# Performance work log

Hardware: AMD Instinct MI355X
Metric: run time of the kernel (lower is better)

The kernel has to match this reference:

```python
import jax, jax.numpy as jnp
from jax import lax
import numpy as np

D_MODEL = 1024
BATCH = 8
SEQ = 2048
DEPTH = 2
DEC_BATCH = 128
DEC_SEQ = 8

N_META = 16
RW_HEADS = 8
RW_HD = 64
D_RW = RW_HEADS * RW_HD
RW_W_LORA = 64
RW_A_LORA = 64
RW_G_LORA = 128
RW_SHIFT_W = 3 * D_RW + RW_W_LORA + RW_A_LORA + RW_G_LORA
RW_GN_EPS = 64e-5
ML_HEADS = 4
ML_HD = 128
D_ML = ML_HEADS * ML_HD
CONV_W = 4
ML_CHUNK = 64
ML_IN_W = 4 * D_ML + 2 * ML_HEADS
ML_GN_EPS = 1e-5
N_IN = RW_SHIFT_W + ML_IN_W + 2 * D_MODEL
D_FF = 4 * D_MODEL
RMS_EPS = 1e-6


F32 = jnp.float32


def _split(a, sizes):
    idx = [int(i) for i in np.cumsum(sizes)[:-1]]
    return jnp.split(a, idx, axis=-1)


def _rms_norm(x, g):
    xf = x.astype(F32)
    y = xf * lax.rsqrt(jnp.mean(xf * xf, axis=-1, keepdims=True) + RMS_EPS)
    return (y * g.astype(F32)).astype(x.dtype)


def _head_norm(x, g, eps):
    mu = jnp.mean(x, axis=-1, keepdims=True)
    xc = x - mu
    var = jnp.mean(xc * xc, axis=-1, keepdims=True)
    return xc * lax.rsqrt(var + eps) * g.astype(F32)


def _rwkv7_step(S, inp):
    r, w, k, v, kk, a = inp
    sa = jnp.einsum('bhvk,bhk->bhv', S, -kk)
    S = S * w[:, :, None, :] + sa[..., None] * (kk * a)[:, :, None, :] + v[..., None] * k[:, :, None, :]
    return S, jnp.einsum('bhvk,bhk->bhv', S, r)


def _rwkv7_branch(z, shift_buf, S0, mu, w0, w_up, a0, a_up, g_up, k_k, k_a, r_k, gn_g, gn_b):
    B, T, _ = z.shape
    z = z.astype(F32)
    prev = jnp.concatenate([shift_buf[:, None].astype(F32), z[:, :-1]], axis=1)
    zs = z + (prev - z) * mu.astype(F32)
    r, k, v, wl, al, gl = _split(zs, [D_RW, D_RW, D_RW, RW_W_LORA, RW_A_LORA, RW_G_LORA])
    w = -jax.nn.softplus(-(w0.astype(F32) + jnp.tanh(wl) @ w_up.astype(F32))) - 0.5
    decay = jnp.exp(-jnp.exp(w))
    a = jax.nn.sigmoid(a0.astype(F32) + al @ a_up.astype(F32))
    g = jax.nn.sigmoid(gl) @ g_up.astype(F32)
    heads = lambda t: t.reshape(B, T, RW_HEADS, RW_HD)
    kk = heads(k * k_k.astype(F32))
    kk = kk * lax.rsqrt(jnp.maximum(jnp.sum(kk * kk, axis=-1, keepdims=True), 1e-24))
    k = k * (1.0 + (a - 1.0) * k_a.astype(F32))
    r, decay, k, v, a = heads(r), heads(decay), heads(k), heads(v), heads(a)
    tm = lambda t: jnp.swapaxes(t, 0, 1)
    S_T, y = lax.scan(_rwkv7_step, S0.astype(F32), (tm(r), tm(decay), tm(k), tm(v), tm(kk), tm(a)))
    y = tm(y)
    y = _head_norm(y, gn_g, RW_GN_EPS) + gn_b.astype(F32)
    y = y + jnp.sum(r * k * r_k.astype(F32), axis=-1, keepdims=True) * v
    y = y.reshape(B, T, D_RW) * g
    return y, z[:, -1], S_T


def _mlstm_chunk(carry, inp):
    C, n, m = carry
    q, k, v, ig, lf = inp
    L = q.shape[1]
    bt = jnp.swapaxes(jnp.cumsum(lf, axis=1), 1, 2)
    igt = jnp.swapaxes(ig, 1, 2)
    causal = jnp.tril(jnp.ones((L, L), dtype=bool))
    dlog = jnp.where(causal, bt[..., :, None] - bt[..., None, :] + igt[..., None, :], -jnp.inf)
    inter = bt + m[..., None]
    m_t = jnp.maximum(inter, jnp.max(dlog, axis=-1))
    A = jnp.exp(dlog - m_t[..., None])
    sc = jnp.exp(inter - m_t)
    aqk = A * jnp.einsum('blhd,bshd->bhls', q, k)
    num = jnp.einsum('bhls,bshd->blhd', aqk, v) + jnp.swapaxes(sc, 1, 2)[..., None] * jnp.einsum('bhvk,blhk->blhv', C, q)
    den = jnp.sum(aqk, axis=-1) + sc * jnp.einsum('bhk,blhk->bhl', n, q)
    denom = jnp.maximum(jnp.abs(den), jnp.exp(-m_t))
    h = num / jnp.swapaxes(denom, 1, 2)[..., None]
    m_new = m_t[..., -1]
    wc = jnp.exp(bt[..., -1:] - bt + igt - m_new[..., None])
    dec = jnp.exp(bt[..., -1] + m - m_new)
    C_new = dec[..., None, None] * C + jnp.einsum('bhs,bshv,bshk->bhvk', wc, v, k)
    n_new = dec[..., None] * n + jnp.einsum('bhs,bshk->bhk', wc, k)
    return (C_new, n_new, m_new), h


def _mlstm_run(state, seqs, chunk):
    B, T = seqs[0].shape[:2]
    nc = T // chunk
    blk = lambda a: jnp.swapaxes(a.reshape((B, nc, chunk) + a.shape[2:]), 0, 1)
    state, h = lax.scan(_mlstm_chunk, state, tuple(blk(a) for a in seqs))
    h = jnp.swapaxes(h, 0, 1).reshape((B, T) + h.shape[3:])
    return state, h


def _mlstm_branch(z, conv_buf, C0, n0, m0, conv_w, conv_b, i_bias, f_bias, gn_g, n_lead, chunk):
    B, T, _ = z.shape
    z = z.astype(F32)
    qk_raw, v, o, ig, fg = _split(z, [2 * D_ML, D_ML, D_ML, ML_HEADS, ML_HEADS])
    xp = jnp.concatenate([conv_buf.astype(F32), qk_raw], axis=1)
    cw = conv_w.astype(F32)
    qk = conv_b.astype(F32) + xp[:, 0:T] * cw[0]
    for j in range(1, CONV_W):
        qk = qk + xp[:, j:j + T] * cw[j]
    qk = jax.nn.silu(qk)
    q, k = jnp.split(qk, 2, axis=-1)
    heads = lambda t: t.reshape(B, T, ML_HEADS, ML_HD)
    q, k, v = heads(q), heads(k) * (ML_HD ** -0.5), heads(v)
    ig = ig + i_bias.astype(F32)
    lf = jax.nn.log_sigmoid(fg + f_bias.astype(F32))
    state = (C0.astype(F32), n0.astype(F32), m0.astype(F32))
    seqs = (q, k, v, ig, lf)
    if n_lead:
        state, h_lead = _mlstm_run(state, tuple(s[:, :n_lead] for s in seqs), n_lead)
        state, h_rest = _mlstm_run(state, tuple(s[:, n_lead:] for s in seqs), chunk)
        h = jnp.concatenate([h_lead, h_rest], axis=1)
    else:
        state, h = _mlstm_run(state, seqs, chunk)
    h = _head_norm(h, gn_g, ML_GN_EPS).reshape(B, T, D_ML) * jax.nn.sigmoid(o)
    return h, xp[:, -(CONV_W - 1):], state


def _layer(x, st, lp, n_lead, chunk):
    S0, sh0, C0, n0, m0, cb0 = st
    u = _rms_norm(x, lp['pre1'])
    z = u @ lp['w_in']
    z_rw, z_ml, z_gate = _split(z, [RW_SHIFT_W, ML_IN_W, 2 * D_MODEL])
    ya, sh1, S1 = _rwkv7_branch(z_rw, sh0, S0, lp['rw_mu'], lp['rw_w0'], lp['rw_w_up'], lp['rw_a0'],
                                lp['rw_a_up'], lp['rw_g_up'], lp['rw_k_k'], lp['rw_k_a'], lp['rw_r_k'],
                                lp['rw_gn_g'], lp['rw_gn_b'])
    yb, cb1, (C1, n1, m1) = _mlstm_branch(z_ml, cb0, C0, n0, m0, lp['ml_conv_w'], lp['ml_conv_b'],
                                          lp['ml_i_bias'], lp['ml_f_bias'], lp['ml_gn_g'], n_lead, chunk)
    ga, gb = jnp.split(jax.nn.sigmoid(z_gate.astype(F32)), 2, axis=-1)
    merged = ga * (ya @ lp['p_a'].astype(F32)) + gb * (yb @ lp['p_b'].astype(F32))
    h = x + _rms_norm(merged.astype(x.dtype) @ lp['w_out'], lp['post1'])
    u2 = _rms_norm(h, lp['pre2'])
    f = jnp.square(jax.nn.relu(u2 @ lp['w_ff_up'])) @ lp['w_ff_down']
    out = h + _rms_norm(f, lp['post2'])
    dt = x.dtype
    return out, (S1.astype(dt), sh1.astype(dt), C1.astype(dt), n1.astype(dt), m1.astype(dt), cb1.astype(dt))


def setup_inputs(seed: int = 0) -> dict:
    key = jax.random.key(seed)
    ks = jax.random.split(key, 40)
    nrm = lambda i, shape, s: jax.random.normal(ks[i], shape, F32) * s
    L = DEPTH
    d = {}
    d['x_prompt'] = nrm(0, (BATCH, SEQ, D_MODEL), 1.0)
    d['x_sample'] = nrm(1, (DEC_BATCH, DEC_SEQ, D_MODEL), 1.0)
    d['state_rwkv_S'] = nrm(2, (L, DEC_BATCH, RW_HEADS, RW_HD, RW_HD), 0.1)
    d['state_rwkv_shift'] = nrm(3, (L, DEC_BATCH, RW_SHIFT_W), 1.0)
    d['state_mlstm_C'] = nrm(4, (L, DEC_BATCH, ML_HEADS, ML_HD, ML_HD), 0.3)
    d['state_mlstm_n'] = nrm(5, (L, DEC_BATCH, ML_HEADS, ML_HD), 0.3)
    d['state_mlstm_m'] = nrm(6, (L, DEC_BATCH, ML_HEADS), 0.5)
    d['state_mlstm_conv'] = nrm(7, (L, DEC_BATCH, CONV_W - 1, 2 * D_ML), 1.0)
    d['meta_tokens'] = nrm(8, (N_META, D_MODEL), 1.0)
    d['w_in'] = nrm(9, (L, D_MODEL, N_IN), D_MODEL ** -0.5)
    d['rw_mu'] = jax.random.uniform(ks[10], (L, RW_SHIFT_W), F32)
    d['rw_w0'] = jax.random.uniform(ks[11], (L, D_RW), F32, -6.0, 1.0)
    d['rw_w_up'] = nrm(12, (L, RW_W_LORA, D_RW), 0.5 * RW_W_LORA ** -0.5)
    d['rw_a0'] = nrm(13, (L, D_RW), 0.5)
    d['rw_a_up'] = nrm(14, (L, RW_A_LORA, D_RW), 0.5 * RW_A_LORA ** -0.5)
    d['rw_g_up'] = nrm(15, (L, RW_G_LORA, D_RW), RW_G_LORA ** -0.5)
    d['rw_k_k'] = 0.85 + nrm(16, (L, D_RW), 0.02)
    d['rw_k_a'] = 1.0 + nrm(17, (L, D_RW), 0.02)
    d['rw_r_k'] = nrm(18, (L, RW_HEADS, RW_HD), 0.1)
    d['rw_gn_g'] = 1.0 + nrm(19, (L, RW_HEADS, RW_HD), 0.02)
    d['rw_gn_b'] = nrm(20, (L, RW_HEADS, RW_HD), 0.02)
    d['ml_conv_w'] = nrm(21, (L, CONV_W, 2 * D_ML), CONV_W ** -0.5)
    d['ml_conv_b'] = nrm(22, (L, 2 * D_ML), 0.01)
    d['ml_i_bias'] = nrm(23, (L, ML_HEADS), 0.1)
    d['ml_f_bias'] = jnp.linspace(3.0, 6.0, ML_HEADS, dtype=F32)[None] + nrm(24, (L, ML_HEADS), 0.1)
    d['ml_gn_g'] = 1.0 + nrm(25, (L, ML_HEADS, ML_HD), 0.02)
    d['p_a'] = nrm(26, (L, D_RW, D_MODEL), D_RW ** -0.5)
    d['p_b'] = nrm(27, (L, D_ML, D_MODEL), D_ML ** -0.5)
    d['w_out'] = nrm(28, (L, D_MODEL, D_MODEL), D_MODEL ** -0.5)
    d['pre1'] = 1.0 + nrm(29, (L, D_MODEL), 0.02)
    d['post1'] = 1.0 + nrm(30, (L, D_MODEL), 0.02)
    d['pre2'] = 1.0 + nrm(31, (L, D_MODEL), 0.02)
    d['post2'] = 1.0 + nrm(32, (L, D_MODEL), 0.02)
    d['w_ff_up'] = nrm(33, (L, D_MODEL, D_FF), D_MODEL ** -0.5)
    d['w_ff_down'] = nrm(34, (L, D_FF, D_MODEL), D_FF ** -0.5)
    return d


def reference(x_prompt, x_sample, state_rwkv_S, state_rwkv_shift, state_mlstm_C, state_mlstm_n,
              state_mlstm_m, state_mlstm_conv, meta_tokens, w_in, rw_mu, rw_w0, rw_w_up, rw_a0, rw_a_up,
              rw_g_up, rw_k_k, rw_k_a, rw_r_k, rw_gn_g, rw_gn_b, ml_conv_w, ml_conv_b, ml_i_bias, ml_f_bias,
              ml_gn_g, p_a, p_b, w_out, pre1, post1, pre2, post2, w_ff_up, w_ff_down):
    B = x_prompt.shape[0]
    dt = x_prompt.dtype
    xp = jnp.concatenate([jnp.broadcast_to(meta_tokens[None].astype(dt), (B, N_META, D_MODEL)), x_prompt], axis=1)
    xs = x_sample
    zero_state = (jnp.zeros((B, RW_HEADS, RW_HD, RW_HD), F32), jnp.zeros((B, RW_SHIFT_W), F32),
                  jnp.zeros((B, ML_HEADS, ML_HD, ML_HD), F32), jnp.zeros((B, ML_HEADS, ML_HD), F32),
                  jnp.zeros((B, ML_HEADS), F32), jnp.zeros((B, CONV_W - 1, 2 * D_ML), F32))
    p_states, s_states = [], []
# ... rest of the reference not shown
```

## Files before the change

kernel.hip:

```cpp
#include <hip/hip_runtime.h>
#include <hip/hip_cooperative_groups.h>
#include <cstdio>
#include <cstdint>
namespace cg = cooperative_groups;

typedef unsigned short bf16;
typedef __attribute__((ext_vector_type(8))) __bf16 b8;
typedef __attribute__((ext_vector_type(16))) float f32x16;
typedef __attribute__((ext_vector_type(4))) float f32x4;

constexpr int MT = 17536;
constexpr int ROW_META = 16384;
constexpr int ROW_S = 16512;
constexpr int ZW = 3840;
constexpr int NIN = 5896;
constexpr int NTHR = 512;

constexpr size_t O_YS = 16777216;
constexpr size_t O_PS = O_YS + 1048576;
constexpr size_t O_PSH = O_PS + 524288;
constexpr size_t O_PC = O_PSH + 28672;
constexpr size_t O_PN = O_PC + 1048576;
constexpr size_t O_PM = O_PN + 8192;
constexpr size_t O_PCV = O_PM + 64;
// ... 156 lines not shown
  bf16* U = (bf16*)(p.ws + OFF_U) + (size_t)row * 1024;
  float acc[8];
#pragma unroll
  for (int j = 0; j < 8; ++j) acc[j] = 0.f;
#pragma unroll
  for (int i = 0; i < 4; ++i) {
    float4 gg = *(const float4*)(g + i * 256 + lane * 4);
    float u0 = x[i].x * r * gg.x, u1 = x[i].y * r * gg.y, u2 = x[i].z * r * gg.z, u3 = x[i].w * r * gg.w;
    uint2 pk; pk.x = pack2(u0, u1); pk.y = pack2(u2, u3);
    *(uint2*)(U + i * 256 + lane * 4) = pk;
    if (gates) {
      float uu[4] = {u0, u1, u2, u3};
#pragma unroll
      for (int j = 0; j < 4; ++j) {
        const float4* w = (const float4*)(win_gate + (size_t)(i * 256 + lane * 4 + j) * NIN);
        float4 w0 = w[0], w1 = w[1];
        acc[0] += uu[j] * w0.x; acc[1] += uu[j] * w0.y; acc[2] += uu[j] * w0.z; acc[3] += uu[j] * w0.w;
        acc[4] += uu[j] * w1.x; acc[5] += uu[j] * w1.y; acc[6] += uu[j] * w1.z; acc[7] += uu[j] * w1.w;
      }
    }
  }
  if (gates) {
#pragma unroll
    for (int j = 0; j < 8; ++j) acc[j] = wave_sum(acc[j]);
    if (lane == 0) {
      float* G = (float*)(p.ws + OFF_G) + (size_t)row * 8;
      *(float4*)G = make_float4(acc[0], acc[1], acc[2], acc[3]);
      *(float4*)(G + 4) = make_float4(acc[4], acc[5], acc[6], acc[7]);
    }
  }
}

__device__ __forceinline__ const float* init_src(const P& p, int row) {
  return row < ROW_META ? p.in[0] + (size_t)row * 1024
       : row < ROW_S ? p.in[8] + (size_t)((row - ROW_META) & 15) * 1024
                     : p.in[1] + (size_t)(row - ROW_S) * 1024;
}
__device__ __forceinline__ void phase_init_rows(const P& p) {
  const int tid_ = tidx(); const int lane = tid_ & 63, wave = tid_ >> 6;
  for (int row = blockIdx.x * 8 + wave; row < MT; row += gridDim.x * 8) {
    const float* src = row < ROW_META ? p.in[0] + (size_t)row * 1024
                     : row < ROW_S ? p.in[8] + (size_t)((row - ROW_META) & 15) * 1024
                                   : p.in[1] + (size_t)(row - ROW_S) * 1024;
    float4 x[4]; load_row(src, lane, x);
    float r = rsqrtf(row_ss(x) * (1.f / 1024.f) + 1e-6f);
    emit_u(p, row, lane, x, r, p.in[29], p.in[9] + 3840, true);
  }
}

__device__ __forceinline__ void phase_post1(const P& p, int l) {
  const int tid_ = tidx(); const int lane = tid_ & 63, wave = tid_ >> 6;
  const bf16* T = (const bf16*)(p.ws + OFF_T);
  const int stride = gridDim.x * 8;
  int row = blockIdx.x * 8 + wave;
  float4 t[4], x[4];
  if (row < MT) { load_row_bf(T + (size_t)row * 1024, lane, t); load_row(l == 0 ? init_src(p, row) : (const float*)xh_row(p, row), lane, x); }
  while (row < MT) {
    const int nrow = row + stride;
    float4 tn[4], xn[4];
    if (nrow < MT) { load_row_bf(T + (size_t)nrow * 1024, lane, tn); load_row(l == 0 ? init_src(p, nrow) : (const float*)xh_row(p, nrow), lane, xn); }
    float* xr = xh_row(p, row);
    float r = rsqrtf(row_ss(t) * (1.f / 1024.f) + 1e-6f);
#pragma unroll
    for (int i = 0; i < 4; ++i) {
      float4 g = *(const float4*)(p.in[30] + l * 1024 + i * 256 + lane * 4);
      x[i].x += t[i].x * r * g.x; x[i].y += t[i].y * r * g.y; x[i].z += t[i].z * r * g.z; x[i].w += t[i].w * r * g.w;
    }
    store_row(xr, lane, x);
    float r2 = rsqrtf(row_ss(x) * (1.f / 1024.f) + 1e-6f);
    emit_u(p, row, lane, x, r2, p.in[31] + l * 1024, nullptr, false);
    if (nrow < MT) {
#pragma unroll
      for (int i = 0; i < 4; ++i) { t[i] = tn[i]; x[i] = xn[i]; }
    }
    row = nrow;
  }
}
__device__ __forceinline__ void phase_post2(const P& p, int l) {
  const int tid_ = tidx(); const int lane = tid_ & 63, wave = tid_ >> 6;
  const bf16* T = (const bf16*)(p.ws + OFF_T);
  const int stride = gridDim.x * 8;
  int row = blockIdx.x * 8 + wave;
  float4 t[4], x[4];
  if (row < MT) { load_row_bf(T + (size_t)row * 1024, lane, t); load_row(xh_row(p, row), lane, x); }
  while (row < MT) {
    const int nrow = row + stride;
    float4 tn[4], xn[4];
    if (nrow < MT) { load_row_bf(T + (size_t)nrow * 1024, lane, tn); load_row(xh_row(p, nrow), lane, xn); }
    float* xr = xh_row(p, row);
    float r = rsqrtf(row_ss(t) * (1.f / 1024.f) + 1e-6f);
#pragma unroll
    for (int i = 0; i < 4; ++i) {
      float4 g = *(const float4*)(p.in[32] + l * 1024 + i * 256 + lane * 4);
      x[i].x += t[i].x * r * g.x; x[i].y += t[i].y * r * g.y; x[i].z += t[i].z * r * g.z; x[i].w += t[i].w * r * g.w;
    }
    store_row(xr, lane, x);
    if (l == 0) {
      float r2 = rsqrtf(row_ss(x) * (1.f / 1024.f) + 1e-6f);
      emit_u(p, row, lane, x, r2, p.in[29] + 1024, p.in[9] + (size_t)1024 * NIN + 3840, true);
    }
    if (nrow < MT) {
#pragma unroll
      for (int i = 0; i < 4; ++i) { t[i] = tn[i]; x[i] = xn[i]; }
    }
    row = nrow;
  }
}

namespace pg8 {
#define PG8_LAS __attribute__((address_space(3)))
typedef short bf16x8 __attribute__((ext_vector_type(8)));
typedef unsigned u32x4 __attribute__((ext_vector_type(4)));
constexpr int BM = 256, BK = 64, HALF = 128, HTB = HALF * BK * 2, STAGE_BYTES = 8 * HTB, NXCD = 8, WGM = 8;
__device__ __forceinline__ int lds_byte(int r, int c) { const int st = (r >> 4) * 2 + (c >> 5), rr = r & 15, cc = c & 31, ob = rr * 64 + cc * 2; return st * 1024 + (ob ^ (((ob >> 9) & 1) << 5)); }
__device__ __forceinline__ void stage_rc(int b, int& R, int& C) { const int st = b / 1024, sb = b % 1024, swz = sb ^ (((sb >> 9) & 1) << 5); R = (st >> 1) * 16 + swz / 64; C = (st & 1) * 32 + (swz % 64) / 2; }
__device__ __forceinline__ int perm32(int rho) { const int n = rho >> 4, i = rho & 15; return 8 * (i >> 2) + 4 * n + (i & 3); }
struct Unit { int pm, pn; };
struct Gemm { const bf16* A; const bf16* Bt; int K; };
struct StaticOrder {
  int nM, nN, nwg, G, c;
  __device__ void init(int M, int N, int G_, int c_) { nM = M / BM; nN = N / BM; nwg = nM * nN; G = G_; c = c_; }
  __device__ bool next(int i, Unit& u) const {
    const long L = (long)i * G + c; if (L >= nwg) return false;
    int wgid = (int)L; { const int q = nwg / NXCD, r = nwg % NXCD, xcd = wgid % NXCD, off = wgid / NXCD; wgid = (xcd < r ? xcd * (q + 1) : r * (q + 1) + (xcd - r) * q) + off; }
    const int nig = WGM * nN, gid = wgid / nig, fm = gid * WGM, gsz = (nM - fm) < WGM ? (nM - fm) : WGM;
    u.pm = fm + ((wgid % nig) % gsz); u.pn = (wgid % nig) / gsz; return true;
  }
  __device__ __forceinline__ void a_ready(const Unit&) const {}
  __device__ __forceinline__ void done(const Unit&) const {}
};
struct DoneOrder : StaticOrder {
  unsigned* ready;
  __device__ __forceinline__ void done(const Unit& u) const {
    asm volatile("s_waitcnt vmcnt(0)" ::: "memory");
    if ((threadIdx.x & 63) == 0) __hip_atomic_fetch_add(ready + 64 * u.pm, 1u, __ATOMIC_RELAXED, __HIP_MEMORY_SCOPE_AGENT);
  }
};
struct WaitOrder : StaticOrder {
  const unsigned* ready; unsigned need;
  __device__ __forceinline__ void a_ready(const Unit& u) const {
    if (threadIdx.x < 64) {
      unsigned polls = 0;
      while ((unsigned)__builtin_amdgcn_readfirstlane(__hip_atomic_load(ready + 64 * u.pm, __ATOMIC_RELAXED, __HIP_MEMORY_SCOPE_AGENT)) < need) {
        __builtin_amdgcn_s_sleep(2);
        if (++polls > (1u << 21)) break;
      }
      __builtin_amdgcn_fence(__ATOMIC_ACQUIRE, "agent");
      asm volatile("s_waitcnt vmcnt(0)" ::: "memory");
    }
    asm volatile("" ::: "memory"); __builtin_amdgcn_s_barrier(); asm volatile("" ::: "memory");
  }
};
struct UpOrder {
  int G, c, h; unsigned* ready;
  __device__ bool next(int i, Unit& u) const {
    int L;
    if (h < 0 || h > G / 2) { L = c + G * i; if (L >= 552) return false; }
    else if (c < h) { if (i > 0) return false; L = 552 - h + c; }
    else { L = (c - h) + (G - h) * i; if (L >= 552 - h) return false; }
    u.pm = L >> 3; u.pn = L & 7; return true;
  }
  __device__ __forceinline__ void a_ready(const Unit&) const {}
  __device__ __forceinline__ void done(const Unit& u) const {
    asm volatile("s_waitcnt vmcnt(0)" ::: "memory");
    if ((threadIdx.x & 63) == 0) __hip_atomic_fetch_add(ready + 64 * u.pm, 1u, __ATOMIC_RELAXED, __HIP_MEMORY_SCOPE_AGENT);
  }
};
struct DownOrder {
  int G, c, h; const unsigned* ready; unsigned need;
  __device__ bool next(int i, Unit& u) const {
    int L;
// ... 161 lines not shown
          if (ACT == 3) {
            const uint4 old = *(const uint4*)(rowp + bj * HALF);
            float f[8]; unpack8(old, f);
#pragma unroll
            for (int j = 0; j < 4; ++j) { v0[j] += f[j]; v1[j] += f[4 + j]; }
          }
          if (ACT == 2) {
            const uint4 old = *(const uint4*)(rowp + bj * HALF);
            float f[8]; unpack8(old, f);
#pragma unroll
            for (int j = 0; j < 4; ++j) { v0[j] = sigmoidf(v0[j]) * f[j]; v1[j] = sigmoidf(v1[j]) * f[4 + j]; }
          }
          u32x4 w; w.x = cvt_pk_bf16(v0[0], v0[1]); w.y = cvt_pk_bf16(v0[2], v0[3]); w.z = cvt_pk_bf16(v1[0], v1[1]); w.w = cvt_pk_bf16(v1[2], v1[3]);
          if (ACT == 1 || ACT == 2) {
            bf16* dstp = rowp + bj * HALF;
            asm volatile("global_store_dwordx4 %0, %1, off sc1\n\ts_nop 1" :: "v"(dstp), "v"(w) : "memory");
          } else
          *(u32x4*)(rowp + bj * HALF) = w;
        }
      }
  }
};
template <bool ACCUM> struct EpiF {
  static constexpr bool PERM = false;
  float* C; int ldc;
  __device__ __forceinline__ void operator()(const f32x4 (&acc)[2][2][4][2], const Unit& u, int wr, int wc, int fr, int fq) const {
    const int row0 = u.pm * BM + wr * 64 + fr, col0 = u.pn * BM + wc * 32 + 4 * fq;
#pragma unroll
    for (int ai = 0; ai < 2; ++ai)
#pragma unroll
      for (int m = 0; m < 4; ++m) {
        float* rowp = C + (size_t)(row0 + ai * HALF + m * 16) * ldc + col0;
#pragma unroll
        for (int bj = 0; bj < 2; ++bj)
#pragma unroll
          for (int n = 0; n < 2; ++n) {
            f32x4 v = acc[ai][bj][m][n];
            if (ACCUM) v += *(const f32x4*)(rowp + bj * HALF + n * 16);
            *(f32x4*)(rowp + bj * HALF + n * 16) = v;
          }
      }
  }
};
}

#define LDS3(l) ((PG8_LAS unsigned char*)(l))
__device__ __forceinline__ void phase_gemm_in(const P& p, int l, unsigned char* lds) {
  pg8::Gemm g{(const bf16*)(p.ws + OFF_U), (const bf16*)p.ws + (size_t)l * WBL + W_IN, 1024};
  pg8::StaticOrder S; S.init(MP, ZW, gridDim.x, blockIdx.x);
  pg8::EpiB<0> E{(bf16*)(p.ws + OFF_BIG), ZW, 1 << 20};
  pg8::gemm_phase(LDS3(lds), g, S, E);
}
__device__ __forceinline__ void phase_gemm_v(const P& p, int l, unsigned char* lds) {
  pg8::Gemm g{(const bf16*)(p.ws + OFF_YA), (const bf16*)p.ws + (size_t)l * WBL + W_PA, 512};
  pg8::PairUpOrder S{(int)gridDim.x, (int)blockIdx.x, 276 - (int)gridDim.x};
  pg8::EpiB<0> E{(bf16*)(p.ws + OFF_BIG), 2048, 69};
  pg8::gemm_phase(LDS3(lds), g, S, E);
}
__device__ __forceinline__ void phase_gemm_gate(const P& p, int l, unsigned char* lds) {
  pg8::Gemm g{(const bf16*)(p.ws + OFF_U), (const bf16*)p.ws + (size_t)l * WBL + W_IN + (size_t)3840 * 1024, 1024};
  pg8::UpOrder S; S.G = gridDim.x; S.c = blockIdx.x; S.h = 276 - (int)gridDim.x;
  S.ready = (unsigned*)(p.ws + OFF_CNT) + (size_t)(4 + l) * 69 * 64;
  pg8::EpiB<2> E{(bf16*)(p.ws + OFF_BIG), 2048, 1 << 20};
  pg8::gemm_phase(LDS3(lds), g, S, E);
}
__device__ __forceinline__ void phase_gemm_out(const P& p, int l, unsigned char* lds) {
  pg8::Gemm g{(const bf16*)(p.ws + OFF_BIG), (const bf16*)p.ws + (size_t)l * WBL + W_OUT2, 2048};
  pg8::DownOrder S; S.G = gridDim.x; S.c = blockIdx.x; S.h = 276 - (int)gridDim.x;
  S.ready = (const unsigned*)(p.ws + OFF_CNT) + (size_t)(4 + l) * 69 * 64; S.need = 64u;
  pg8::EpiB<0> E{(bf16*)(p.ws + OFF_T), 1024, 1 << 20};
  pg8::gemm_phase(LDS3(lds), g, S, E);
}
__device__ __forceinline__ void phase_gemm_up(const P& p, int l, int hf, unsigned char* lds) {
  pg8::Gemm g{(const bf16*)(p.ws + OFF_U), (const bf16*)p.ws + (size_t)l * WBL + W_UP + (size_t)hf * 2048 * 1024, 1024};
  pg8::UpOrder S; S.G = gridDim.x; S.c = blockIdx.x; S.h = 276 - (int)gridDim.x;
  S.ready = (unsigned*)(p.ws + OFF_CNT) + (size_t)(l * 2 + hf) * 69 * 64;
  pg8::EpiB<1> E{(bf16*)(p.ws + OFF_BIG), 2048, 1 << 20};
  pg8::gemm_phase(LDS3(lds), g, S, E);
}
__device__ __forceinline__ void phase_gemm_down(const P& p, int l, int hf, unsigned char* lds) {
  pg8::Gemm g{(const bf16*)(p.ws + OFF_BIG), (const bf16*)p.ws + (size_t)l * WBL + W_DN + (size_t)hf * 1024 * 2048, 2048};
  pg8::DownOrder S; S.G = gridDim.x; S.c = blockIdx.x; S.h = 276 - (int)gridDim.x;
  S.ready = (const unsigned*)(p.ws + OFF_CNT) + (size_t)(l * 2 + hf) * 69 * 64; S.need = 64u;
  if (hf) { pg8::EpiB<3> E{(bf16*)(p.ws + OFF_T), 1024, 1 << 20}; pg8::gemm_phase(LDS3(lds), g, S, E); }
  else { pg8::EpiB<0> E{(bf16*)(p.ws + OFF_T), 1024, 1 << 20}; pg8::gemm_phase(LDS3(lds), g, S, E); }
}

constexpr int RTC = 32;
constexpr int RW_R = 0, RW_KR = 8192, RW_V = 16384, RW_DEC = 24576, RW_A = 32768, RW_G = 40960, RW_NKK = 49152,
              RW_KKA = 57344, RW_KP = 65536, RW_YR = 73728, RW_RK = 81920, RW_MU = 82048, RW_AW = 83840, RW_AA = 88448, RW_AG = 93056;

struct RwRegs { uint4 cur[4], prv[4]; };

__device__ __forceinline__ int rw_col(int seg, int h) {
  return seg < 8 ? h * 64 + seg * 8
       : seg < 16 ? 512 + h * 64 + (seg - 8) * 8
       : seg < 24 ? 1024 + h * 64 + (seg - 16) * 8
                  : 1536 + (seg - 24) * 8;
}
__device__ __forceinline__ void rw_issue(const P& p, int tid, int l, int type, int b, int h, int t0, int ntok, RwRegs& rg) {
  const bf16* Z = (const bf16*)(p.ws + OFF_BIG);
#pragma unroll
  for (int i = 0; i < 4; ++i) {
    int vec = tid + NTHR * i;
    rg.cur[i] = make_uint4(0, 0, 0, 0); rg.prv[i] = make_uint4(0, 0, 0, 0);
    if (vec < RTC * 56) {
      int tok = vec / 56, seg = vec % 56;
      if (tok < ntok) {
        int col = rw_col(seg, h);
        int t = t0 + tok;
        rg.cur[i] = *(const uint4*)(Z + (size_t)seq_row(type, b, t) * ZW + col);
        if (t > 0) rg.prv[i] = *(const uint4*)(Z + (size_t)seq_row(type, b, t - 1) * ZW + col);
        else if (type) {
          const float* s = p.in[3] + ((size_t)l * 128 + b) * 1792 + col;
          float f[8];
#pragma unroll
          for (int e = 0; e < 8; ++e) f[e] = s[e];
          rg.prv[i] = pack8(f);
        }
      }
    }
  }
}
__device__ __forceinline__ float fast_tanh(float x) { return 1.f - 2.f * __builtin_amdgcn_rcpf(1.f + __expf(2.f * x)); }

__device__ __forceinline__ void rwkv_item(const P& p, int l, int type, int b, int h, unsigned char* lds0) {
  const int tid = tidx(), lane = tid & 63, wave = tid >> 6;
  const int T = type ? 8 : 2064;
  const int nchunks = type ? 1 : 65;
  const int hc0 = l * 512 + h * 64;

  b8 bw[4];
  {
    const int c = h * 64 + (wave & 3) * 16 + (lane & 15);
    const int q = lane >> 4;
#pragma unroll
    for (int f = 0; f < 4; ++f) {
      const float* src; int kbase;
      if (wave < 4) { src = (f < 2 ? p.in[12] : p.in[14]) + (size_t)l * 64 * 512; kbase = (f & 1) * 32 + q * 8; }
      else { src = p.in[15] + (size_t)l * 128 * 512; kbase = f * 32 + q * 8; }
      float v[8];
#pragma unroll
      for (int e = 0; e < 8; ++e) v[e] = src[(size_t)(kbase + e) * 512 + c];
      uint4 pk = pack8(v);
      bw[f] = __builtin_bit_cast(b8, pk);
    }
  }
  const int cc = (wave & 3) * 16 + (lane & 15);
  const float w0c = p.in[11][hc0 + cc], a0c = p.in[13][hc0 + cc];
  const int c4 = (tid & 15) * 4;
  const float4 kkc = *(const float4*)(p.in[16] + hc0 + c4), kac = *(const float4*)(p.in[17] + hc0 + c4), rkc = *(const float4*)(p.in[18] + hc0 + c4);
  const float4 gnc = *(const float4*)(p.in[19] + hc0 + c4), gbc = *(const float4*)(p.in[20] + hc0 + c4);
  {
    float* MU = (float*)(lds0 + RW_MU);
    if (tid < 448) MU[tid] = p.in[10][l * 1792 + rw_col(tid >> 3, h) + (tid & 7)];
  }
  const int rp = lane >> 4, kq = lane & 15;
  const int ra = wave * 8 + rp * 2, k0 = kq * 4;
  float Sa[4], Sb[4];
  if (type) {
    const float* s0 = p.in[2] + (((size_t)l * 128 + b) * 8 + h) * 4096;
    float4 a = *(const float4*)(s0 + ra * 64 + k0), bq = *(const float4*)(s0 + (ra + 1) * 64 + k0);
    Sa[0] = a.x; Sa[1] = a.y; Sa[2] = a.z; Sa[3] = a.w; Sb[0] = bq.x; Sb[1] = bq.y; Sb[2] = bq.z; Sb[3] = bq.w;
  } else {
#pragma unroll
    for (int j = 0; j < 4; ++j) { Sa[j] = 0.f; Sb[j] = 0.f; }
  }
  RwRegs rg;
// ... 314 lines not shown
  return make_float4(__uint_as_float(v.x), __uint_as_float(v.y), __uint_as_float(v.z), __uint_as_float(v.w));
}
#define CONS_LOAD(slotidx_)                                                                \
  do { const unsigned so_ = (unsigned)(slotidx_) * (unsigned)(RING_SLOT_F * 4) + (unsigned)tid * 16u; \
    cr0 = ld_sc1_f4(rsrc, so_ + 0 * 8192u); cr1 = ld_sc1_f4(rsrc, so_ + 1 * 8192u);       \
    cr2 = ld_sc1_f4(rsrc, so_ + 2 * 8192u); cr3 = ld_sc1_f4(rsrc, so_ + 3 * 8192u);       \
    cr4 = ld_sc1_f4(rsrc, so_ + 4 * 8192u); cr5 = ld_sc1_f4(rsrc, so_ + 5 * 8192u);       \
    cr6 = ld_sc1_f4(rsrc, so_ + 6 * 8192u);                                                \
    crk = __uint_as_float(__builtin_amdgcn_raw_buffer_load_b32(rsrc, (unsigned)(slotidx_) * (unsigned)(RING_SLOT_F * 4) + 7u * 8192u + (unsigned)(tid & 31) * 4u, 0, 16)); } while (0)

__device__ __forceinline__ void rwkv_consumer(const P& p, int l, int b, int h, unsigned char* lds0) {
  const int tid = tidx(), lane = tid & 63, wave = tid >> 6;
  const int T = 2064, nchunks = 65;
  const int hc0 = l * 512 + h * 64;
  int item_opq = 0; asm volatile("" : "+s"(item_opq));
  const int item = b * 8 + h + item_opq;
  unsigned* flags = (unsigned*)(p.ws + OFF_FLAG) + ((size_t)l * 64 + item) * 64;
  const float* ring = (const float*)(p.ws + OFF_RING) + (size_t)item * RING_NSLOT * RING_SLOT_F;
  const int c4 = (tid & 15) * 4;
  const float4 gnc = *(const float4*)(p.in[19] + hc0 + c4), gbc = *(const float4*)(p.in[20] + hc0 + c4);
  const int rp = lane >> 4, kq = lane & 15;
  const int ra = wave * 8 + rp * 2, k0 = kq * 4;
  float Sa[4], Sb[4];
#pragma unroll
  for (int j = 0; j < 4; ++j) { Sa[j] = 0.f; Sb[j] = 0.f; }
  float4 cr0, cr1, cr2, cr3, cr4, cr5, cr6; float crk;
  const __amdgpu_buffer_rsrc_t rsrc = __builtin_amdgcn_make_buffer_rsrc((void*)ring, (short)0, RING_NSLOT * RING_SLOT_F * 4, 0x00020000);
  if (tid == 0) wait_flag(flags, 1u);
  __syncthreads();
  CONS_LOAD(0);
  unsigned fl_seen = 0u;
  if (tid == 0) fl_seen = ld_flag(flags);
#pragma unroll 1
  for (int c = 0; c < nchunks; ++c) {
    int opq = 0;
    asm volatile("" : "+v"(opq));
    unsigned char* lds = lds0 + opq;
    float* R = (float*)(lds + RW_R); float* V = (float*)(lds + RW_V);
    float* DEC = (float*)(lds + RW_DEC); float* GG = (float*)(lds + RW_G);
    float* NKK = (float*)(lds + RW_NKK); float* KKA = (float*)(lds + RW_KKA); float* KP = (float*)(lds + RW_KP);
    float* YR = (float*)(lds + RW_YR); float* RK = (float*)(lds + RW_RK);
    const int t0 = c * RTC;
    const int ntok = (T - t0) < RTC ? (T - t0) : RTC;
    *(float4*)(R + tid * 4) = cr0; *(float4*)(V + tid * 4) = cr1; *(float4*)(DEC + tid * 4) = cr2;
    *(float4*)(GG + tid * 4) = cr3; *(float4*)(NKK + tid * 4) = cr4; *(float4*)(KKA + tid * 4) = cr5;
    *(float4*)(KP + tid * 4) = cr6;
    if (tid < 32) RK[tid] = crk;
    if (tid == 0 && c + 1 < nchunks && fl_seen < (unsigned)(c + 2)) wait_flag(flags, (unsigned)(c + 2));
    __syncthreads();
    if (tid == 0) __hip_atomic_store(flags + 32, (unsigned)(c + 1), __ATOMIC_RELAXED, __HIP_MEMORY_SCOPE_AGENT);
    if (c + 1 < nchunks) CONS_LOAD((c + 1) % RING_NSLOT);
    if (tid == 0) fl_seen = ld_flag(flags);
    {
      const bool odd = (lane & 1) != 0, hi2 = (lane & 2) != 0;
      float sa, sb;
      {
        const float4 nk = *(const float4*)(NKK + k0);
        sa = sum16(Sa[0] * nk.x + Sa[1] * nk.y + Sa[2] * nk.z + Sa[3] * nk.w);
        sb = sum16(Sb[0] * nk.x + Sb[1] * nk.y + Sb[2] * nk.z + Sb[3] * nk.w);
      }
#define RW_LOAD(KA, KP_, DC, RR, NK, VV, tt)                                                         \
      { const int t_ = (tt) < ntok ? (tt) : ntok - 1; const int tn_ = (t_ + 1 < ntok ? t_ + 1 : t_) * 64; \
        KA = *(const float4*)(KKA + t_ * 64 + k0); KP_ = *(const float4*)(KP + t_ * 64 + k0);            \
        DC = *(const float4*)(DEC + t_ * 64 + k0); RR = *(const float4*)(R + t_ * 64 + k0);             \
        NK = *(const float4*)(NKK + tn_ + k0); VV = *(const float2*)(V + t_ * 64 + ra); }
#define RW_STEP(KA, KP_, DC, RR, NK, VV, tt)                                                         \
      { Sa[0] = Sa[0] * DC.x + (sa * KA.x + VV.x * KP_.x); Sa[1] = Sa[1] * DC.y + (sa * KA.y + VV.x * KP_.y); \
        Sa[2] = Sa[2] * DC.z + (sa * KA.z + VV.x * KP_.z); Sa[3] = Sa[3] * DC.w + (sa * KA.w + VV.x * KP_.w); \
        Sb[0] = Sb[0] * DC.x + (sb * KA.x + VV.y * KP_.x); Sb[1] = Sb[1] * DC.y + (sb * KA.y + VV.y * KP_.y); \
        Sb[2] = Sb[2] * DC.z + (sb * KA.z + VV.y * KP_.z); Sb[3] = Sb[3] * DC.w + (sb * KA.w + VV.y * KP_.w); \
        const float pA = Sa[0] * NK.x + Sa[1] * NK.y + Sa[2] * NK.z + Sa[3] * NK.w;                  \
        const float pB = Sb[0] * NK.x + Sb[1] * NK.y + Sb[2] * NK.z + Sb[3] * NK.w;                  \
        const float pC = Sa[0] * RR.x + Sa[1] * RR.y + Sa[2] * RR.z + Sa[3] * RR.w;                  \
        const float pD = Sb[0] * RR.x + Sb[1] * RR.y + Sb[2] * RR.z + Sb[3] * RR.w;                  \
        const float X = (odd ? pB : pA) + dppf<0xB1>(odd ? pA : pB);                                 \
        const float Y = (odd ? pD : pC) + dppf<0xB1>(odd ? pC : pD);                                 \
        float Z = (hi2 ? Y : X) + dppf<0x4E>(hi2 ? X : Y);                                           \
        Z += dppf<0x124>(Z); Z += dppf<0x128>(Z);                                                    \
        sa = dppf<0x00>(Z); sb = dppf<0x55>(Z);                                                      \
        if ((kq & 14) == 2) YR[(tt) * 64 + ra + (kq & 1)] = Z; }
      float4 ka0, kp0, dc0, rr0, nk0, ka1, kp1, dc1, rr1, nk1; float2 vv0, vv1;
      RW_LOAD(ka0, kp0, dc0, rr0, nk0, vv0, 0)
#pragma unroll 1
      for (int t = 0; t < ntok; t += 16) {
        RW_LOAD(ka1, kp1, dc1, rr1, nk1, vv1, t + 1)
        __builtin_amdgcn_sched_barrier(0);
        RW_STEP(ka0, kp0, dc0, rr0, nk0, vv0, t + 0)
        __builtin_amdgcn_sched_barrier(0);
        RW_LOAD(ka0, kp0, dc0, rr0, nk0, vv0, t + 2)
        __builtin_amdgcn_sched_barrier(0);
        RW_STEP(ka1, kp1, dc1, rr1, nk1, vv1, t + 1)
        __builtin_amdgcn_sched_barrier(0);
        RW_LOAD(ka1, kp1, dc1, rr1, nk1, vv1, t + 3)
        __builtin_amdgcn_sched_barrier(0);
        RW_STEP(ka0, kp0, dc0, rr0, nk0, vv0, t + 2)
        __builtin_amdgcn_sched_barrier(0);
        RW_LOAD(ka0, kp0, dc0, rr0, nk0, vv0, t + 4)
        __builtin_amdgcn_sched_barrier(0);
        RW_STEP(ka1, kp1, dc1, rr1, nk1, vv1, t + 3)
        __builtin_amdgcn_sched_barrier(0);
        RW_LOAD(ka1, kp1, dc1, rr1, nk1, vv1, t + 5)
        __builtin_amdgcn_sched_barrier(0);
        RW_STEP(ka0, kp0, dc0, rr0, nk0, vv0, t + 4)
        __builtin_amdgcn_sched_barrier(0);
        RW_LOAD(ka0, kp0, dc0, rr0, nk0, vv0, t + 6)
        __builtin_amdgcn_sched_barrier(0);
        RW_STEP(ka1, kp1, dc1, rr1, nk1, vv1, t + 5)
        __builtin_amdgcn_sched_barrier(0);
        RW_LOAD(ka1, kp1, dc1, rr1, nk1, vv1, t + 7)
        __builtin_amdgcn_sched_barrier(0);
        RW_STEP(ka0, kp0, dc0, rr0, nk0, vv0, t + 6)
        __builtin_amdgcn_sched_barrier(0);
        RW_LOAD(ka0, kp0, dc0, rr0, nk0, vv0, t + 8)
        __builtin_amdgcn_sched_barrier(0);
        RW_STEP(ka1, kp1, dc1, rr1, nk1, vv1, t + 7)
        __builtin_amdgcn_sched_barrier(0);
        RW_LOAD(ka1, kp1, dc1, rr1, nk1, vv1, t + 9)
        __builtin_amdgcn_sched_barrier(0);
        RW_STEP(ka0, kp0, dc0, rr0, nk0, vv0, t + 8)
        __builtin_amdgcn_sched_barrier(0);
        RW_LOAD(ka0, kp0, dc0, rr0, nk0, vv0, t + 10)
        __builtin_amdgcn_sched_barrier(0);
        RW_STEP(ka1, kp1, dc1, rr1, nk1, vv1, t + 9)
        __builtin_amdgcn_sched_barrier(0);
        RW_LOAD(ka1, kp1, dc1, rr1, nk1, vv1, t + 11)
        __builtin_amdgcn_sched_barrier(0);
        RW_STEP(ka0, kp0, dc0, rr0, nk0, vv0, t + 10)
        __builtin_amdgcn_sched_barrier(0);
        RW_LOAD(ka0, kp0, dc0, rr0, nk0, vv0, t + 12)
        __builtin_amdgcn_sched_barrier(0);
        RW_STEP(ka1, kp1, dc1, rr1, nk1, vv1, t + 11)
        __builtin_amdgcn_sched_barrier(0);
        RW_LOAD(ka1, kp1, dc1, rr1, nk1, vv1, t + 13)
        __builtin_amdgcn_sched_barrier(0);
        RW_STEP(ka0, kp0, dc0, rr0, nk0, vv0, t + 12)
        __builtin_amdgcn_sched_barrier(0);
        RW_LOAD(ka0, kp0, dc0, rr0, nk0, vv0, t + 14)
        __builtin_amdgcn_sched_barrier(0);
        RW_STEP(ka1, kp1, dc1, rr1, nk1, vv1, t + 13)
        __builtin_amdgcn_sched_barrier(0);
        RW_LOAD(ka1, kp1, dc1, rr1, nk1, vv1, t + 15)
        __builtin_amdgcn_sched_barrier(0);
        RW_STEP(ka0, kp0, dc0, rr0, nk0, vv0, t + 14)
        __builtin_amdgcn_sched_barrier(0);
        RW_LOAD(ka0, kp0, dc0, rr0, nk0, vv0, t + 16)
        __builtin_amdgcn_sched_barrier(0);
        RW_STEP(ka1, kp1, dc1, rr1, nk1, vv1, t + 15)
        __builtin_amdgcn_sched_barrier(0);
      }
#undef RW_LOAD
#undef RW_STEP
    }
    __syncthreads();
    {
      const int tok = tid >> 4;
      const float4 y = *(const float4*)(YR + tok * 64 + c4);
      const float4 vv = *(const float4*)(V + tok * 64 + c4);
      const float4 gg = *(const float4*)(GG + tok * 64 + c4);
      float mean = sum16(y.x + y.y + y.z + y.w) * (1.f / 64.f);
      float d0 = y.x - mean, d1 = y.y - mean, d2 = y.z - mean, d3 = y.w - mean;
      float rs = rsqrtf(sum16(d0 * d0 + d1 * d1 + d2 * d2 + d3 * d3) * (1.f / 64.f) + 64e-5f);
      float rk = RK[tok];
      float o0 = (d0 * rs * gnc.x + gbc.x + rk * vv.x) * gg.x;
      float o1 = (d1 * rs * gnc.y + gbc.y + rk * vv.y) * gg.y;
      float o2 = (d2 * rs * gnc.z + gbc.z + rk * vv.z) * gg.z;
      float o3 = (d3 * rs * gnc.w + gbc.w + rk * vv.w) * gg.w;
      if (tok < ntok) {
        bf16* ya = (bf16*)(p.ws + OFF_YA) + (size_t)seq_row(0, b, t0 + tok) * 512 + h * 64 + c4;
        uint2 pk; pk.x = pack2(o0, o1); pk.y = pack2(o2, o3);
        *(uint2*)ya = pk;
      }
    }
    __syncthreads();
  }
  {
    float* so = p.out + O_PS + (((size_t)l * 8 + b) * 8 + h) * 4096;
    *(float4*)(so + ra * 64 + k0) = make_float4(Sa[0], Sa[1], Sa[2], Sa[3]);
    *(float4*)(so + (ra + 1) * 64 + k0) = make_float4(Sb[0], Sb[1], Sb[2], Sb[3]);
  }
}

constexpr int ML_Q = 0, ML_K = 17408, ML_K2 = 34816, ML_V = 52224, ML_CB = 69632, ML_AQ = 104448, ML_HS = 113664,
              ML_SG = 149056, ML_SM = 149312, ML_SSC = 149568, ML_SEMT = 149824, ML_SWC = 150080, ML_SNQ = 150336,
              ML_SRD = 150592, ML_SN = 150848, ML_MISC = 151360, ML_CW = 151424, ML_GN = 156544;

__device__ __forceinline__ b8 gather_frag(const bf16* base  ) {
  unsigned w[4];
#pragma unroll
  for (int e = 0; e < 4; ++e) w[e] = (unsigned)base[(2 * e) * 136] | ((unsigned)base[(2 * e + 1) * 136] << 16);
  uint4 pk = make_uint4(w[0], w[1], w[2], w[3]);
  return __builtin_bit_cast(b8, pk);
}

#define ML_PTRS(base)                                                                                                   \
  bf16* Qs = (bf16*)((base) + ML_Q); bf16* Ks = (bf16*)((base) + ML_K); bf16* K2s = (bf16*)((base) + ML_K2);             \
  bf16* Vs = (bf16*)((base) + ML_V); bf16* Cb = (bf16*)((base) + ML_CB); bf16* AQ = (bf16*)((base) + ML_AQ);             \
  float* Hs = (float*)((base) + ML_HS); bf16* RAW = (bf16*)((base) + ML_HS); float* sG = (float*)((base) + ML_SG);       \
  float* sM = (float*)((base) + ML_SM);                                                                                  \
  float* sSC = (float*)((base) + ML_SSC); float* sEMT = (float*)((base) + ML_SEMT); float* sWC = (float*)((base) + ML_SWC); \
  float* sNQ = (float*)((base) + ML_SNQ); float* sRD = (float*)((base) + ML_SRD); float* sN = (float*)((base) + ML_SN);  \
  float* misc = (float*)((base) + ML_MISC); float* CW = (float*)((base) + ML_CW); float* GN = (float*)((base) + ML_GN);  \
  (void)Qs; (void)Ks; (void)K2s; (void)Vs; (void)Cb; (void)AQ; (void)Hs; (void)RAW; (void)sG; (void)sM; (void)sSC;       \
  (void)sEMT; (void)sWC; (void)sNQ; (void)sRD; (void)sN; (void)misc; (void)CW; (void)GN;

struct MlRegs { uint4 raw[5]; };

__device__ __forceinline__ void ml_issue(const P& p, int tid, int l, int type, int b, int h, int tb, int L, MlRegs& rg) {
  const bf16* Z = (const bf16*)(p.ws + OFF_BIG);
#pragma unroll
  for (int i = 0; i < 5; ++i) {
    rg.raw[i] = make_uint4(0, 0, 0, 0);
    const int idx = tid + NTHR * i;
    const int rr = idx >> 5, vq = idx & 31;
    if (rr < L + 3) {
      const int t = tb - 3 + rr;
      const int qc = (vq >> 4) * 512 + h * 128 + (vq & 15) * 8;
      if (t >= 0) rg.raw[i] = *(const uint4*)(Z + (size_t)seq_row(type, b, t) * ZW + 1792 + qc);
      else if (type) {
        const float* cs = p.in[7] + (((size_t)l * 128 + b) * 3 + (t + 3)) * 1024 + qc;
        float f[8];
#pragma unroll
        for (int e = 0; e < 8; ++e) f[e] = cs[e];
        rg.raw[i] = pack8(f);
      }
    }
  }
}

__device__ __forceinline__ void mlstm_item(const P& p, int l, int type, int b, int h, unsigned char* lds) {
  const int tid = tidx(), lane = tid & 63, wave = tid >> 6;
  const int r31 = lane & 31, hh = lane >> 5;
// ... 477 lines not shown
```

Baseline: 2.896 ms.

## Split FFN down-projection halves into separate buffers and halve RWKV scan unroll

Each half of the FFN down GEMM now writes its own bf16 buffer with a plain store epilogue. Before, the second half used an accumulating epilogue on the shared buffer. The post-norm phase loads both buffers and sums them per row. This removes the read-modify-write ordering between the two halves at the cost of a second row read and an extra rounding step. The RWKV recurrence loop is also unrolled by 8 tokens instead of 16, which cuts code size and register pressure but adds more loop overhead.

New measurement: 2.879 ms. About the same (-0.6%).

```diff
diff --git a/kernel.hip b/kernel.hip
--- a/kernel.hip
+++ b/kernel.hip
@@ -262,11 +262,14 @@
   const int stride = gridDim.x * 8;
   int row = blockIdx.x * 8 + wave;
   float4 t[4], x[4];
-  if (row < MT) { load_row_bf(T + (size_t)row * 1024, lane, t); load_row(xh_row(p, row), lane, x); }
+  const bf16* T2 = T + (size_t)MP * 1024;
+#define LOAD_T2(dst_, row_) do { float4 tb_[4]; load_row_bf(T + (size_t)(row_) * 1024, lane, dst_); load_row_bf(T2 + (size_t)(row_) * 1024, lane, tb_); \
+    _Pragma("unroll") for (int i_ = 0; i_ < 4; ++i_) { dst_[i_].x += tb_[i_].x; dst_[i_].y += tb_[i_].y; dst_[i_].z += tb_[i_].z; dst_[i_].w += tb_[i_].w; } } while (0)
+  if (row < MT) { LOAD_T2(t, row); load_row(xh_row(p, row), lane, x); }
   while (row < MT) {
     const int nrow = row + stride;
     float4 tn[4], xn[4];
-    if (nrow < MT) { load_row_bf(T + (size_t)nrow * 1024, lane, tn); load_row(xh_row(p, nrow), lane, xn); }
+    if (nrow < MT) { LOAD_T2(tn, nrow); load_row(xh_row(p, nrow), lane, xn); }
     float* xr = xh_row(p, row);
     float r = rsqrtf(row_ss(t) * (1.f / 1024.f) + 1e-6f);
 #pragma unroll
@@ -594,8 +597,8 @@
   pg8::Gemm g{(const bf16*)(p.ws + OFF_BIG), (const bf16*)p.ws + (size_t)l * WBL + W_DN + (size_t)hf * 1024 * 2048, 2048};
   pg8::DownOrder S; S.G = gridDim.x; S.c = blockIdx.x; S.h = 276 - (int)gridDim.x;
   S.ready = (const unsigned*)(p.ws + OFF_CNT) + (size_t)(l * 2 + hf) * 69 * 64; S.need = 64u;
-  if (hf) { pg8::EpiB<3> E{(bf16*)(p.ws + OFF_T), 1024, 1 << 20}; pg8::gemm_phase(LDS3(lds), g, S, E); }
-  else { pg8::EpiB<0> E{(bf16*)(p.ws + OFF_T), 1024, 1 << 20}; pg8::gemm_phase(LDS3(lds), g, S, E); }
+  pg8::EpiB<0> E{(bf16*)(p.ws + OFF_T) + (size_t)hf * MP * 1024, 1024, 1 << 20};
+  pg8::gemm_phase(LDS3(lds), g, S, E);
 }
 
 constexpr int RTC = 32;
@@ -1076,7 +1079,7 @@
       float4 ka0, kp0, dc0, rr0, nk0, ka1, kp1, dc1, rr1, nk1; float2 vv0, vv1;
       RW_LOAD(ka0, kp0, dc0, rr0, nk0, vv0, 0)
 #pragma unroll 1
-      for (int t = 0; t < ntok; t += 16) {
+      for (int t = 0; t < ntok; t += 8) {
         RW_LOAD(ka1, kp1, dc1, rr1, nk1, vv1, t + 1)
         __builtin_amdgcn_sched_barrier(0);
         RW_STEP(ka0, kp0, dc0, rr0, nk0, vv0, t + 0)
@@ -1109,38 +1112,6 @@
         __builtin_amdgcn_sched_barrier(0);
         RW_STEP(ka1, kp1, dc1, rr1, nk1, vv1, t + 7)
         __builtin_amdgcn_sched_barrier(0);
-        RW_LOAD(ka1, kp1, dc1, rr1, nk1, vv1, t + 9)
-        __builtin_amdgcn_sched_barrier(0);
-        RW_STEP(ka0, kp0, dc0, rr0, nk0, vv0, t + 8)
-        __builtin_amdgcn_sched_barrier(0);
-        RW_LOAD(ka0, kp0, dc0, rr0, nk0, vv0, t + 10)
-        __builtin_amdgcn_sched_barrier(0);
-        RW_STEP(ka1, kp1, dc1, rr1, nk1, vv1, t + 9)
-        __builtin_amdgcn_sched_barrier(0);
-        RW_LOAD(ka1, kp1, dc1, rr1, nk1, vv1, t + 11)
-        __builtin_amdgcn_sched_barrier(0);
-        RW_STEP(ka0, kp0, dc0, rr0, nk0, vv0, t + 10)
-        __builtin_amdgcn_sched_barrier(0);
-        RW_LOAD(ka0, kp0, dc0, rr0, nk0, vv0, t + 12)
-        __builtin_amdgcn_sched_barrier(0);
-        RW_STEP(ka1, kp1, dc1, rr1, nk1, vv1, t + 11)
-        __builtin_amdgcn_sched_barrier(0);
-        RW_LOAD(ka1, kp1, dc1, rr1, nk1, vv1, t + 13)
-        __builtin_amdgcn_sched_barrier(0);
-        RW_STEP(ka0, kp0, dc0, rr0, nk0, vv0, t + 12)
-        __builtin_amdgcn_sched_barrier(0);
-        RW_LOAD(ka0, kp0, dc0, rr0, nk0, vv0, t + 14)
-        __builtin_amdgcn_sched_barrier(0);
-        RW_STEP(ka1, kp1, dc1, rr1, nk1, vv1, t + 13)
-        __builtin_amdgcn_sched_barrier(0);
-        RW_LOAD(ka1, kp1, dc1, rr1, nk1, vv1, t + 15)
-        __builtin_amdgcn_sched_barrier(0);
-        RW_STEP(ka0, kp0, dc0, rr0, nk0, vv0, t + 14)
-        __builtin_amdgcn_sched_barrier(0);
-        RW_LOAD(ka0, kp0, dc0, rr0, nk0, vv0, t + 16)
-        __builtin_amdgcn_sched_barrier(0);
-        RW_STEP(ka1, kp1, dc1, rr1, nk1, vv1, t + 15)
-        __builtin_amdgcn_sched_barrier(0);
       }
 #undef RW_LOAD
 #undef RW_STEP
```
